# Performance work log

Measured on AMD Instinct MI355X. Metric: run time of the kernel, lower is better.

Reference implementation:

```python
"""Two layers of a hybrid diffusion / flow-matching trunk with parallel head groups
(multi-scale pooling | differential attention | chunked spatial-gating MLP) followed
by a dense SwiGLU FFN, adaLN-modulated by a conditioning vector, with the context
as an un-noised prefix that runs through the same layer weights.

Inputs
  x_prompt (BATCH, SEQ, D_MODEL)          context tokens of new requests (group i)
  x_sample (DEC_BATCH, DEC_SEQ, D_MODEL)  noisy latent tokens on a flattened GRID_W-wide grid (group ii)
  cache_k  (DEC_BATCH, DEPTH, PAST_LEN, N_HEADS, 2*QK_DIM)  cached context keys [k1 | k2] per layer
  cache_v  (DEC_BATCH, DEPTH, PAST_LEN, N_HEADS, V_DIM)     cached context values per layer
  c        (DEC_BATCH, D_MODEL)  conditioning of the latent requests
  c_ctx    (D_MODEL,)            learned constant conditioning of context tokens
  followed by the per-layer weights stacked on a leading DEPTH axis.
Output tuple
  (y_prompt    (BATCH, SEQ, D_MODEL),
   y_sample    (DEC_BATCH, DEC_SEQ, D_MODEL),
   new_cache_k (BATCH, DEPTH, SEQ, N_HEADS, 2*QK_DIM),
   new_cache_v (BATCH, DEPTH, SEQ, N_HEADS, V_DIM))
"""
import math
import jax, jax.numpy as jnp
from jax import lax
import numpy as np

D_MODEL = 1024
BATCH = 16
SEQ = 256
DEPTH = 2
DEC_BATCH = 8
DEC_SEQ = 1024
PAST_LEN = 256

GRID_W = 64
POOL_WINDOWS = (2, 4, 8, 16)
N_POOL_GROUPS = len(POOL_WINDOWS)
POOL_WIDTH = D_MODEL // 4
POOL_GROUP = POOL_WIDTH // N_POOL_GROUPS
ATTN_WIDTH = D_MODEL // 2
N_HEADS = 4
V_DIM = ATTN_WIDTH // N_HEADS
QK_DIM = V_DIM // 2
Q_BLOCK = 128
ROPE_BASE = 10000.0
ROPE_AXIS_DIM = QK_DIM // 2
CHUNK = 128
SGU_WIDTH = D_MODEL // 4
SGU_GROUPS = 4
SGU_GROUP_DIM = SGU_WIDTH // SGU_GROUPS
QK_WIDTH = N_HEADS * 2 * QK_DIM
IN_WIDTH = POOL_WIDTH + 2 * QK_WIDTH + ATTN_WIDTH + 2 * SGU_WIDTH
MIX_WIDTH = POOL_WIDTH + ATTN_WIDTH + SGU_WIDTH
SPLITS = (POOL_WIDTH, POOL_WIDTH + QK_WIDTH, POOL_WIDTH + 2 * QK_WIDTH,
          POOL_WIDTH + 2 * QK_WIDTH + ATTN_WIDTH)
D_FF = -(-8 * D_MODEL // (3 * 256)) * 256
N_MOD = 6
EPS = 1e-6


def rms_norm(x, g):
    xf = x.astype(jnp.float32)
    y = xf * lax.rsqrt(jnp.mean(xf * xf, axis=-1, keepdims=True) + EPS)
    return (y * g.astype(jnp.float32)).astype(x.dtype)


def layer_norm(x, g):
    xf = x.astype(jnp.float32)
    mu = jnp.mean(xf, axis=-1, keepdims=True)
    xc = xf - mu
    y = xc * lax.rsqrt(jnp.mean(xc * xc, axis=-1, keepdims=True) + EPS)
    return (y * g.astype(jnp.float32)).astype(x.dtype)


def ada_modulation(cond, w, b):
    m = jax.nn.silu(cond) @ w + b
    return jnp.split(m[:, None, :], N_MOD, axis=-1)


def multiscale_pool(x):
    L = x.shape[1]
    xf = x.astype(jnp.float32)
    cs = jnp.concatenate([jnp.zeros_like(xf[:, :1]), jnp.cumsum(xf, axis=1)], axis=1)
    t = np.arange(L)
    outs = []
    for g, w in enumerate(POOL_WINDOWS):
        lo = np.clip(t - w // 2, 0, L)
        hi = np.clip(t + w - w // 2, 0, L)
        sl = slice(g * POOL_GROUP, (g + 1) * POOL_GROUP)
        seg = cs[..., sl]
        cnt = jnp.asarray((hi - lo).astype(np.float32))[None, :, None]
        outs.append((seg[:, hi] - seg[:, lo]) / cnt - xf[..., sl])
    return jnp.concatenate(outs, axis=-1).astype(x.dtype)


def axial_rope_tables(L):
    n_rows = L // GRID_W
    rows = np.repeat(np.arange(n_rows), GRID_W).astype(np.float32)
    cols = np.tile(np.arange(GRID_W), n_rows).astype(np.float32)
    inv = 1.0 / (ROPE_BASE ** (np.arange(0, ROPE_AXIS_DIM, 2, dtype=np.float32) / ROPE_AXIS_DIM))
    ar, ac = rows[:, None] * inv[None], cols[:, None] * inv[None]
    return (jnp.asarray(np.cos(ar)), jnp.asarray(np.sin(ar)),
            jnp.asarray(np.cos(ac)), jnp.asarray(np.sin(ac)))


def _rotate(x, cos, sin):
    n = x.shape[-1] // 2
    x1, x2 = x[..., :n], x[..., n:]
    c, s = cos[None, :, None, :], sin[None, :, None, :]
    return jnp.concatenate([x1 * c - x2 * s, x2 * c + x1 * s], axis=-1)


def apply_axial_rope(x, cos_r, sin_r, cos_c, sin_c):
    xf = x.astype(jnp.float32)
    xr = _rotate(xf[..., :ROPE_AXIS_DIM], cos_r, sin_r)
    xc = _rotate(xf[..., ROPE_AXIS_DIM:], cos_c, sin_c)
    return jnp.concatenate([xr, xc], axis=-1).astype(x.dtype)


def diff_attention(q1, q2, k1, k2, v, lam):
    B, Lq = q1.shape[:2]
    nb = Lq // Q_BLOCK
    scale = QK_DIM ** -0.5

    def to_blocks(q):
        return q.reshape(B, nb, Q_BLOCK, N_HEADS, QK_DIM).transpose(1, 0, 2, 3, 4)

    def block(args):
        a1, a2 = args
        s1 = jnp.einsum('bqhd,bkhd->bhqk', a1, k1, preferred_element_type=jnp.float32) * scale
        s2 = jnp.einsum('bqhd,bkhd->bhqk', a2, k2, preferred_element_type=jnp.float32) * scale
        p = jax.nn.softmax(s1, axis=-1) - lam * jax.nn.softmax(s2, axis=-1)
        return jnp.einsum('bhqk,bkhe->bqhe', p.astype(v.dtype), v)

    out = lax.map(block, (to_blocks(q1), to_blocks(q2)))
    return out.transpose(1, 0, 2, 3, 4).reshape(B, Lq, N_HEADS, V_DIM)


def chunk_spatial_gating(uv, g_n, w_s, b_s):
    B, L, _ = uv.shape
    u, v = jnp.split(jax.nn.gelu(uv), 2, axis=-1)
    v = layer_norm(v, g_n).reshape(B, L // CHUNK, CHUNK, SGU_GROUPS, SGU_GROUP_DIM)
    v = jnp.einsum('gpq,bnqgc->bnpgc', w_s, v) + b_s.T[None, None, :, :, None]
    return u * v.reshape(B, L, SGU_WIDTH)


def setup_inputs(seed: int = 0) -> dict:
    key = jax.random.key(seed)
    ks = jax.random.split(key, 32)
    f32 = jnp.float32
    nrm = lambda k, shape, s: (jax.random.normal(k, shape, f32) * s)
    gain = lambda k, shape: 1.0 + 0.02 * jax.random.normal(k, shape, f32)
    return {
        "x_prompt": nrm(ks[0], (BATCH, SEQ, D_MODEL), 1.0),
        "x_sample": nrm(ks[1], (DEC_BATCH, DEC_SEQ, D_MODEL), 1.0),
        "cache_k": nrm(ks[2], (DEC_BATCH, DEPTH, PAST_LEN, N_HEADS, 2 * QK_DIM), 1.0),
        "cache_v": nrm(ks[3], (DEC_BATCH, DEPTH, PAST_LEN, N_HEADS, V_DIM), 1.0),
        "c": nrm(ks[4], (DEC_BATCH, D_MODEL), 1.0),
        "c_ctx": nrm(ks[5], (D_MODEL,), 1.0),
        "norm1_g": gain(ks[6], (DEPTH, D_MODEL)),
        "w_ada": nrm(ks[7], (DEPTH, D_MODEL, N_MOD * D_MODEL), 0.5 * D_MODEL ** -0.5),
        "b_ada": nrm(ks[8], (DEPTH, N_MOD * D_MODEL), 0.02),
        "w_in": nrm(ks[9], (DEPTH, D_MODEL, IN_WIDTH), D_MODEL ** -0.5),
        "w_pool": nrm(ks[10], (DEPTH, N_POOL_GROUPS, POOL_GROUP, POOL_GROUP), POOL_GROUP ** -0.5),
        "pool_scale": gain(ks[11], (DEPTH, POOL_WIDTH)),
        "lam_q1": nrm(ks[12], (DEPTH, QK_DIM), 0.1),
        "lam_k1": nrm(ks[13], (DEPTH, QK_DIM), 0.1),
        "lam_q2": nrm(ks[14], (DEPTH, QK_DIM), 0.1),
        "lam_k2": nrm(ks[15], (DEPTH, QK_DIM), 0.1),
        "subln_g": gain(ks[16], (DEPTH, V_DIM)),
        "sgu_norm_g": gain(ks[17], (DEPTH, SGU_WIDTH)),
        "w_sgu": nrm(ks[18], (DEPTH, SGU_GROUPS, CHUNK, CHUNK), CHUNK ** -0.5),
        "b_sgu": nrm(ks[19], (DEPTH, SGU_GROUPS, CHUNK), 0.02),
        "w_out": nrm(ks[20], (DEPTH, MIX_WIDTH, D_MODEL), MIX_WIDTH ** -0.5),
        "norm2_g": gain(ks[21], (DEPTH, D_MODEL)),
        "w_ffn_in": nrm(ks[22], (DEPTH, D_MODEL, 2 * D_FF), D_MODEL ** -0.5),
        "w_ffn_out": nrm(ks[23], (DEPTH, D_FF, D_MODEL), D_FF ** -0.5),
        "final_g": gain(ks[24], (D_MODEL,)),
    }


def reference(x_prompt, x_sample, cache_k, cache_v, c, c_ctx, norm1_g, w_ada, b_ada, w_in,
              w_pool, pool_scale, lam_q1, lam_k1, lam_q2, lam_k2, subln_g, sgu_norm_g,
              w_sgu, b_sgu, w_out, norm2_g, w_ffn_in, w_ffn_out, final_g):

    def layer(x, l, cond, rope, ctx_k, ctx_v):
        B, L, _ = x.shape
        sh1, sc1, g1, sh2, sc2, g2 = ada_modulation(cond, w_ada[l], b_ada[l])
        h = rms_norm(x, norm1_g[l]) * (1.0 + sc1) + sh1
        p_pool, p_q, p_k, p_v, p_uv = jnp.split(h @ w_in[l], SPLITS, axis=-1)

        pooled = multiscale_pool(p_pool).reshape(B, L, N_POOL_GROUPS, POOL_GROUP)
        y_a = jnp.einsum('blgc,gcd->blgd', pooled, w_pool[l]).reshape(B, L, POOL_WIDTH) * pool_scale[l]

        q = p_q.reshape(B, L, N_HEADS, 2, QK_DIM)
        k = p_k.reshape(B, L, N_HEADS, 2, QK_DIM)
        q1, q2, k1, k2 = q[..., 0, :], q[..., 1, :], k[..., 0, :], k[..., 1, :]
        if rope is not None:
            q1, q2, k1, k2 = (apply_axial_rope(t, *rope) for t in (q1, q2, k1, k2))
        k_cat = jnp.concatenate([k1, k2], axis=-1)
        v = p_v.reshape(B, L, N_HEADS, V_DIM)
        if ctx_k is not None:
            k_all = jnp.concatenate([ctx_k, k_cat], axis=1)
            v_all = jnp.concatenate([ctx_v, v], axis=1)
        else:
            k_all, v_all = k_cat, v
        lam_init = 0.8 - 0.6 * math.exp(-0.3 * l)
        lam = (jnp.exp(jnp.sum(lam_q1[l].astype(jnp.float32) * lam_k1[l].astype(jnp.float32)))
               - jnp.exp(jnp.sum(lam_q2[l].astype(jnp.float32) * lam_k2[l].astype(jnp.float32)))
               + lam_init)
        y_b = diff_attention(q1, q2, k_all[..., :QK_DIM], k_all[..., QK_DIM:], v_all, lam)
        y_b = (rms_norm(y_b, subln_g[l]) * (1.0 - lam_init)).reshape(B, L, ATTN_WIDTH)

        y_c = chunk_spatial_gating(p_uv, sgu_norm_g[l], w_sgu[l], b_sgu[l])

        y = jnp.concatenate([y_a, y_b, y_c], axis=-1) @ w_out[l]
        x = x + g1 * y
        h2 = rms_norm(x, norm2_g[l]) * (1.0 + sc2) + sh2
        gate, up = jnp.split(h2 @ w_ffn_in[l], 2, axis=-1)
        x = x + g2 * ((jax.nn.silu(gate) * up) @ w_ffn_out[l])
        return x, k_cat, v

    cond_ctx = c_ctx[None, :]
    xp = x_prompt
    ks_new, vs_new = [], []
    for l in range(DEPTH):
        xp, k_l, v_l = layer(xp, l, cond_ctx, None, None, None)
        ks_new.append(k_l)
        vs_new.append(v_l)
    y_prompt = rms_norm(xp, final_g)
    new_cache_k = jnp.stack(ks_new, axis=1)
    new_cache_v = jnp.stack(vs_new, axis=1)

    rope = axial_rope_tables(x_sample.shape[1])
    xs = x_sample
    for l in range(DEPTH):
        xs, _, _ = layer(xs, l, c, rope, cache_k[:, l], cache_v[:, l])
    y_sample = rms_norm(xs, final_g)

    return (y_prompt, y_sample, new_cache_k, new_cache_v)
```

## Files before the change

### kernel.hip

```cpp
#include <hip/hip_runtime.h>
#include <cstdio>
#include <cstdint>

#define LAS __attribute__((address_space(3)))
typedef unsigned short bf16;
typedef float f32x4 __attribute__((ext_vector_type(4)));
typedef unsigned u32x4 __attribute__((ext_vector_type(4)));
typedef unsigned u32x2 __attribute__((ext_vector_type(2)));

constexpr int D = 1024, MP = 4096, MS = 8192, M = MP + MS;
constexpr int LP = 256, LS = 1024, PAST = 256, LKS = PAST + LS;
constexpr int NIN = 2304, DFF = 2816, NMOD = 6 * D, NCOND = 9;
constexpr int NTHREADS = 512, NWAVES = 8;
constexpr float EPS = 1e-6f;
constexpr float QSCALE = 0.125f * 1.4426950408889634f;
constexpr int C_POOL = 0, C_Q = 256, C_K = 768, C_V = 1280, C_U = 1792, C_VG = 2048;
constexpr size_t OUT_YP = 0, OUT_YS = (size_t)MP * D, OUT_K = (size_t)M * D, OUT_V = OUT_K + (size_t)16 * 2 * 256 * 512;

constexpr size_t MiB = 1u << 20;
constexpr size_t WS_CTL = 0;
constexpr size_t WS_MOD = 1 * MiB;
constexpr size_t WS_ROPE = WS_MOD + 512 * 1024;
constexpr size_t WS_LAM = WS_ROPE + 16 * 1024;
constexpr size_t WS_WIN = 2 * MiB;
constexpr size_t WS_WOUT = WS_WIN + (size_t)2 * NIN * D * 2;
constexpr size_t WS_WF1 = WS_WOUT + (size_t)2 * D * D * 2;
constexpr size_t WS_WF2 = WS_WF1 + (size_t)2 * 2 * DFF * D * 2;
constexpr size_t WS_H = WS_WF2 + (size_t)2 * D * DFF * 2;
constexpr size_t WS_Q = WS_H + (size_t)M * D * 2;
constexpr size_t WS_KP = WS_Q + (size_t)M * 512 * 2;
constexpr size_t WS_KS = WS_KP + (size_t)16 * 256 * 512 * 2;
constexpr size_t WS_VTP = WS_KS + (size_t)8 * LKS * 512 * 2;
constexpr size_t WS_VTS = WS_VTP + (size_t)16 * 4 * 128 * 256 * 2;
constexpr size_t WS_PP = WS_VTS + (size_t)8 * 4 * 128 * LKS * 2;
constexpr size_t WS_U = WS_PP + (size_t)M * 256 * 2;
constexpr size_t WS_VG = WS_U + (size_t)M * 256 * 2;
constexpr size_t WS_MIX = WS_VG + (size_t)M * 256 * 2;
constexpr size_t WS_ACT = WS_MIX + (size_t)M * D * 2;
constexpr size_t WS_END = WS_ACT + (size_t)M * DFF * 2;
static_assert(WS_END <= 256 * MiB, "d_ws map exceeds 256 MiB");

constexpr int PHASE_LDS = 147456;
constexpr int LDSCTL_OFF = PHASE_LDS;
constexpr int LDS_BYTES = PHASE_LDS + 1024;
constexpr int CW_BAR = 4096;
constexpr size_t CTL_ZERO_BYTES = 65536;
#ifndef N_LAUNCHES
#define N_LAUNCHES 1
#endif

__device__ __forceinline__ unsigned f2bf(float f) { unsigned u = __builtin_bit_cast(unsigned, f); return (u + 0x7fffu + ((u >> 16) & 1u)) >> 16; }
__device__ __forceinline__ unsigned pk2(float lo, float hi) { return f2bf(lo) | (f2bf(hi) << 16); }
__device__ __forceinline__ float bf2f(unsigned b) { return __builtin_bit_cast(float, b << 16); }
__device__ __forceinline__ float bflo(unsigned w) { return __builtin_bit_cast(float, w << 16); }
__device__ __forceinline__ float bfhi(unsigned w) { return __builtin_bit_cast(float, w & 0xffff0000u); }
__device__ __forceinline__ float wave_sum(float v) {
#pragma unroll
    for (int o = 1; o < 64; o <<= 1) v += __shfl_xor(v, o);
    return v;
}
__device__ __forceinline__ float wave_max(float v) {
#pragma unroll
    for (int o = 1; o < 64; o <<= 1) v = fmaxf(v, __shfl_xor(v, o));
    return v;
}
__device__ __forceinline__ int perm16(int t) { return (t & ~12) | ((t & 4) << 1) | ((t & 8) >> 1); }
__device__ __forceinline__ float gelu_tanh(float x) {
    const float u = 0.7978845608028654f * (x + 0.044715f * x * x * x);
    const float e = __expf(2.0f * u);
    const float t = 1.0f - 2.0f / (e + 1.0f);
    return 0.5f * x * (1.0f + t);
}
__device__ __forceinline__ float silu_f(float x) { return x / (1.0f + __expf(-x)); }
__device__ __forceinline__ int cond_of_row(int m) { return m < MP ? 8 : ((m - MP) >> 10); }

struct Args {
    const float* in[25];
    float* out;
    unsigned char* ws;
    int ph_lo, ph_hi;
};

struct Frame {
    LAS unsigned char* lds;
    int tid, lane, wave;
};
// ... 580 lines not shown
    const int ka = l31 * KROW + (sm * 64 + hh * 8) * 2, va = KT_BYTES + l31 * VROW + hh * 16;
#pragma unroll 1
    for (int i = 0; i < nt; ++i) {
        LAS unsigned char* cur = lds + (i & 1) * STAGE;
        const bool more = (i + 1 < nt);
        if (more) { const bf16* k2 = kg + (size_t)(i + 1) * 64 * 512; const bf16* v2 = vg + (i + 1) * 64;
            sk0 = *(const u32x4*)(k2); sk1 = *(const u32x4*)(k2 + 64); sv0 = *(const u32x4*)(v2); sv1 = *(const u32x4*)(v2 + 32); }
        f32x16 s0, s1;
#pragma unroll
        for (int r = 0; r < 16; ++r) { s0[r] = 0.f; s1[r] = 0.f; }
#pragma unroll
        for (int ks = 0; ks < 4; ++ks) {
            const bf16x8 a0 = *(const LAS bf16x8*)(cur + ka + ks * 32), a1 = *(const LAS bf16x8*)(cur + ka + 32 * KROW + ks * 32);
            s0 = __builtin_amdgcn_mfma_f32_32x32x16_bf16(a0, qf[ks], s0, 0, 0, 0);
            s1 = __builtin_amdgcn_mfma_f32_32x32x16_bf16(a1, qf[ks], s1, 0, 0, 0);
        }
        float mx = fmaxf(s0[0], s1[0]);
#pragma unroll
        for (int r = 1; r < 16; ++r) mx = fmaxf(mx, fmaxf(s0[r], s1[r]));
        mx = fmaxf(mx, __shfl_xor(mx, 32));
        if (__any(mx > m_run)) {
            const float mn = fmaxf(m_run, mx), alpha = __builtin_amdgcn_exp2f(m_run - mn);
#pragma unroll
            for (int db = 0; db < 4; ++db)
#pragma unroll
                for (int r = 0; r < 16; ++r) o[db][r] *= alpha;
            l_run *= alpha; m_run = mn;
        }
        float ps = 0.f;
#pragma unroll
        for (int r = 0; r < 16; ++r) { s0[r] = __builtin_amdgcn_exp2f(s0[r] - m_run); s1[r] = __builtin_amdgcn_exp2f(s1[r] - m_run); ps += s0[r] + s1[r]; }
        l_run += ps;
        bf16x8 pf[4];
        pf[0] = pack8(s0, 0); pf[1] = pack8(s0, 8); pf[2] = pack8(s1, 0); pf[3] = pack8(s1, 8);
#pragma unroll
        for (int db = 0; db < 4; ++db)
#pragma unroll
            for (int st = 0; st < 4; ++st) {
                const bf16x8 a = *(const LAS bf16x8*)(cur + va + db * 32 * VROW + st * 32);
                o[db] = __builtin_amdgcn_mfma_f32_32x32x16_bf16(a, pf[st], o[db], 0, 0, 0);
            }
        if (more) { LAS unsigned char* nx = lds + ((i + 1) & 1) * STAGE;
            *(LAS u32x4*)(nx + kw) = sk0; *(LAS u32x4*)(nx + kw + 128) = sk1; *(LAS u32x4*)(nx + vw) = sv0; *(LAS u32x4*)(nx + vw + 64) = sv1; }
        __syncthreads();
    }
    const float ltot = l_run + __shfl_xor(l_run, 32);
    LAS float* X = (LAS float*)lds + qblk * 128 * 32;
    if (sm == 1) {
        const float sc = lam / ltot;
#pragma unroll
        for (int db = 0; db < 4; ++db)
#pragma unroll
            for (int r = 0; r < 16; ++r) X[(32 * db + (r & 3) + 8 * (r >> 2) + 4 * hh) * 32 + l31] = o[db][r] * sc;
    }
    __syncthreads();
    if (sm == 0) {
        const float sc = 1.0f / ltot; float ss = 0.f;
#pragma unroll
        for (int db = 0; db < 4; ++db)
#pragma unroll
            for (int r = 0; r < 16; ++r) { const float v = o[db][r] * sc - X[(32 * db + (r & 3) + 8 * (r >> 2) + 4 * hh) * 32 + l31]; o[db][r] = v; ss += v * v; }
        ss += __shfl_xor(ss, 32);
        const float rs = post / sqrtf(ss * (1.0f / 128.0f) + EPS);
        bf16* orow = MIXg + (size_t)(qblk * 32 + l31) * D + 4 * hh;
#pragma unroll
        for (int db = 0; db < 4; ++db)
#pragma unroll
            for (int g4 = 0; g4 < 4; ++g4) {
                const int d = 32 * db + 8 * g4;
                const f32x4 gv = *(const f32x4*)(subg + d + 4 * hh);
                const unsigned w0 = cvt_pk(o[db][4 * g4 + 0] * rs * gv.x, o[db][4 * g4 + 1] * rs * gv.y), w1 = cvt_pk(o[db][4 * g4 + 2] * rs * gv.z, o[db][4 * g4 + 3] * rs * gv.w);
                *(u32x2*)(orow + d) = (u32x2){w0, w1};
            }
    }
    __syncthreads();
}
}
namespace mx {
typedef short bf16x8 __attribute__((ext_vector_type(8)));
typedef float f32x16 __attribute__((ext_vector_type(16)));
__device__ __forceinline__ unsigned cvt_pk(float lo, float hi) { unsigned r; asm volatile("v_cvt_pk_bf16_f32 %0, %1, %2" : "=v"(r) : "v"(lo), "v"(hi)); return r; }
__device__ __forceinline__ bf16x8 pack8f(const f32x4 a, const f32x4 b) { u32x4 w; w.x = cvt_pk(a.x, a.y); w.y = cvt_pk(a.z, a.w); w.z = cvt_pk(b.x, b.y); w.w = cvt_pk(b.z, b.w); return __builtin_bit_cast(bf16x8, w); }
constexpr int VROW = 272;
__device__ __forceinline__ void sgu_unit(const Args& a, Frame& F, const int chunk, const int g, const float* gn, const float* wsg, const float* bsg) {
    LAS unsigned char* vt = F.lds;
    const bf16* VG = (const bf16*)(a.ws + WS_VG); const bf16* U = (const bf16*)(a.ws + WS_U); bf16* MIX = (bf16*)(a.ws + WS_MIX);
    const int m0 = chunk * 128, lane = F.lane, l31 = lane & 31, hh = lane >> 5;
    const f32x4 g4 = *(const f32x4*)(gn + 64 * g + 4 * (lane & 15));
#pragma unroll 4
    for (int i = 0; i < 16; ++i) {
        const int q = 16 * F.wave + i;
        const u32x2 w = *(const u32x2*)(VG + (size_t)(m0 + q) * 256 + 4 * lane);
        const float x0 = bflo(w.x), x1 = bfhi(w.x), x2 = bflo(w.y), x3 = bfhi(w.y);
        const float mean = wave_sum((x0 + x1) + (x2 + x3)) * (1.0f / 256.0f);
        const float d0 = x0 - mean, d1 = x1 - mean, d2 = x2 - mean, d3 = x3 - mean;
        const float var = wave_sum((d0 * d0 + d1 * d1) + (d2 * d2 + d3 * d3)) * (1.0f / 256.0f);
        const float r = 1.0f / sqrtf(var + EPS);
        if ((lane >> 4) == g) {
            const int c = 4 * (lane & 15);
            LAS bf16* dst = (LAS bf16*)(vt + c * VROW) + q;
            dst[0] = (bf16)f2bf(d0 * r * g4.x); dst[VROW / 2] = (bf16)f2bf(d1 * r * g4.y); dst[VROW] = (bf16)f2bf(d2 * r * g4.z); dst[3 * VROW / 2] = (bf16)f2bf(d3 * r * g4.w);
        }
    }
    __syncthreads();
    const int cb = F.wave & 1, pb = F.wave >> 1, p = 32 * pb + l31;
    f32x16 acc;
#pragma unroll
    for (int r = 0; r < 16; ++r) acc[r] = 0.f;
    const float* wrow = wsg + ((size_t)g * 128 + p) * 128 + 8 * hh;
    const LAS unsigned char* arow = vt + (32 * cb + l31) * VROW + 16 * hh;
#pragma unroll
    for (int ks = 0; ks < 8; ++ks) {
        const bf16x8 A = *(const LAS bf16x8*)(arow + 32 * ks);
        const bf16x8 B = pack8f(*(const f32x4*)(wrow + 16 * ks), *(const f32x4*)(wrow + 16 * ks + 4));
        acc = __builtin_amdgcn_mfma_f32_32x32x16_bf16(A, B, acc, 0, 0, 0);
    }
    const float bias = bsg[g * 128 + p];
    const bf16* urow = U + (size_t)(m0 + p) * 256 + 64 * g + 32 * cb + 4 * hh;
    bf16* orow = MIX + (size_t)(m0 + p) * D + 768 + 64 * g + 32 * cb + 4 * hh;
#pragma unroll
    for (int q4 = 0; q4 < 4; ++q4) {
        const u32x2 uw = *(const u32x2*)(urow + 8 * q4);
        const unsigned w0 = cvt_pk(bflo(uw.x) * (acc[4 * q4 + 0] + bias), bfhi(uw.x) * (acc[4 * q4 + 1] + bias));
        const unsigned w1 = cvt_pk(bflo(uw.y) * (acc[4 * q4 + 2] + bias), bfhi(uw.y) * (acc[4 * q4 + 3] + bias));
        *(u32x2*)(orow + 8 * q4) = (u32x2){w0, w1};
    }
    __syncthreads();
}
constexpr int QROW = 528;
__device__ __forceinline__ void pool_unit(const Args& a, Frame& F, const int unit, const bf16x8 (&bw)[4], const float ps) {
    LAS float* P = (LAS float*)F.lds;
    LAS unsigned char* Qb = F.lds + 48 * 256 * 4;
    const bf16* PP = (const bf16*)(a.ws + WS_PP); bf16* MIX = (bf16*)(a.ws + WS_MIX);
    const int m0 = unit * 32;
    const bool smp = m0 >= MP;
    const int L = smp ? LS : LP;
    const int t0 = smp ? ((m0 - MP) & 1023) : (m0 & 255);
    const int mseq = m0 - t0;
#pragma unroll 2
    for (int i = F.tid; i < 48 * 64; i += NTHREADS) {
        const int r = i >> 6, c4 = (i & 63) * 4, t = t0 - 8 + r;
        f32x4 v = {0.f, 0.f, 0.f, 0.f};
        if (t >= 0 && t < L) { const u32x2 w = *(const u32x2*)(PP + (size_t)(mseq + t) * 256 + c4); v = (f32x4){bflo(w.x), bfhi(w.x), bflo(w.y), bfhi(w.y)}; }
        *(LAS f32x4*)(P + r * 256 + c4) = v;
    }
    __syncthreads();
#pragma unroll 1
    for (int i = F.tid; i < 32 * 256; i += NTHREADS) {
        const int tt = i >> 8, c = i & 255, hw = 1 << (c >> 6);
        const int t = t0 + tt;
        int lo = t - hw; if (lo < 0) lo = 0;
        int hi = t + hw; if (hi > L) hi = L;
        float sacc = 0.f;
#pragma unroll 1
        for (int u = lo; u < hi; ++u) sacc += P[(u - t0 + 8) * 256 + c];
        *((LAS bf16*)(Qb + tt * QROW) + c) = (bf16)f2bf(sacc / (float)(hi - lo) - P[(tt + 8) * 256 + c]);
    }
    __syncthreads();
    const int g = F.wave >> 1, dblk = F.wave & 1, l31 = F.lane & 31, hh = F.lane >> 5;
    f32x16 acc;
#pragma unroll
    for (int r = 0; r < 16; ++r) acc[r] = 0.f;
#pragma unroll
    for (int ks = 0; ks < 4; ++ks) {
        const bf16x8 A = *(const LAS bf16x8*)(Qb + l31 * QROW + (64 * g + 16 * ks + 8 * hh) * 2);
        acc = __builtin_amdgcn_mfma_f32_32x32x16_bf16(A, bw[ks], acc, 0, 0, 0);
    }
    bf16* o = MIX + (size_t)m0 * D + 64 * g + 32 * dblk + l31;
#pragma unroll
    for (int r = 0; r < 16; ++r) o[(size_t)((r & 3) + 8 * (r >> 2) + 4 * hh) * D] = (bf16)f2bf(acc[r] * ps);
    __syncthreads();
}
}
__device__ __forceinline__ void mixer_phase(const Args& a, Frame& F, int l) {
    const int G = gridDim.x, c = blockIdx.x;
    const int v = (G % 8 == 0) ? (c % 8) * (G / 8) + c / 8 : c;
    const float lam = ((const float*)(a.ws + WS_LAM))[l];
    const float post = 1.0f - ((l == 0) ? 0.2f : (float)(0.8 - 0.6 * 0.7408182206817179));
    const float* subg = inp(F, 16) + l * 128;
    const bf16* Q = (const bf16*)(a.ws + WS_Q); bf16* MIX = (bf16*)(a.ws + WS_MIX);
#pragma unroll 1
    for (int u = v; u < 256; u += G) {
        const int bh = u >> 3, qb = u & 7, b = bh >> 2, h = bh & 3, m0 = MP + b * LS + qb * 128;
        fa::attn_unit(F.lds, Q + (size_t)m0 * 512 + h * 128, (const bf16*)(a.ws + WS_KS) + (size_t)b * LKS * 512 + h * 128, (const bf16*)(a.ws + WS_VTS) + (size_t)(b * 4 + h) * 128 * LKS, LKS,
                      MIX + (size_t)m0 * D + 256 + h * 128, subg, lam, post);
    }
    const bool g256 = (G == 256);
    int a_lo = v, a_hi = 128, a_st = G, s_lo = v, s_hi = 384, s_st = G, p_lo = v, p_hi = 384, p_st = G;
    if (g256) {
        if (v < 128) { a_lo = v; a_hi = v + 1; s_lo = v; s_hi = v + 1; p_lo = 0; p_hi = 0; }
        else { a_lo = 0; a_hi = 0; s_lo = 128 + 2 * (v - 128); s_hi = s_lo + 2; p_lo = 3 * (v - 128); p_hi = p_lo + 3; }
        a_st = 1; s_st = 1; p_st = 1;
    }
#pragma unroll 1
    for (int u = a_lo; u < a_hi; u += a_st) {
        const int bh = u >> 1, qb = u & 1, b = bh >> 2, h = bh & 3, m0 = b * LP + qb * 128;
        fa::attn_unit(F.lds, Q + (size_t)m0 * 512 + h * 128, (const bf16*)(a.ws + WS_KP) + (size_t)b * LP * 512 + h * 128, (const bf16*)(a.ws + WS_VTP) + (size_t)(b * 4 + h) * 128 * LP, LP,
                      MIX + (size_t)m0 * D + 256 + h * 128, subg, lam, post);
    }
    {
        const float* gn = inp(F, 17) + l * 256; const float* wsg = inp(F, 18) + (size_t)l * 4 * 128 * 128; const float* bsg = inp(F, 19) + l * 4 * 128;
#pragma unroll 1
        for (int u = s_lo; u < s_hi; u += s_st) mx::sgu_unit(a, F, u >> 2, u & 3, gn, wsg, bsg);
    }
    if (p_lo < p_hi) {
        const int g = F.wave >> 1, dblk = F.wave & 1, l31 = F.lane & 31, hh = F.lane >> 5;
        const float* wp = inp(F, 10) + (size_t)l * 4 * 64 * 64 + (size_t)g * 4096 + 32 * dblk + l31;
        mx::bf16x8 bw[4];
#pragma unroll
        for (int ks = 0; ks < 4; ++ks) {
            const float* q = wp + (size_t)(16 * ks + 8 * hh) * 64;
            bw[ks] = mx::pack8f((f32x4){q[0], q[64], q[128], q[192]}, (f32x4){q[256], q[320], q[384], q[448]});
        }
        const float ps = (inp(F, 11) + l * 256)[64 * g + 32 * dblk + l31];
#pragma unroll 1
        for (int u = p_lo; u < p_hi; u += p_st) mx::pool_unit(a, F, u, bw, ps);
    }
}

__device__ __forceinline__ void attn_ref(const Args& a, Frame& F, int l) {
    LAS float* wq = (LAS float*)F.lds + F.wave * (128 + 3 * LKS);
    LAS float* ws1 = wq + 128;
    LAS float* ws2 = ws1 + LKS;
    LAS float* wp = ws2 + LKS;
    const bf16* Q = (const bf16*)(a.ws + WS_Q);
    bf16* MIX = (bf16*)(a.ws + WS_MIX);
    const float lam = ((const float*)(a.ws + WS_LAM))[l];
    const float lam_init = (l == 0) ? 0.2f : (float)(0.8 - 0.6 * 0.7408182206817179);
    const float* subg = inp(F, 16) + l * 128;
    const int gw = blockIdx.x * NWAVES + F.wave, NGW = gridDim.x * NWAVES;
#pragma unroll 1
    for (int it = gw; it < M * 4; it += NGW) {
        const int m = it >> 2, h = it & 3;
        const bool smp = m >= MP;
        const int b = smp ? ((m - MP) >> 10) : (m >> 8);
        const int Lk = smp ? LKS : LP, nk = Lk >> 6;
        const bf16* Kb = smp ? (const bf16*)(a.ws + WS_KS) + (size_t)b * LKS * 512 + h * 128 : (const bf16*)(a.ws + WS_KP) + (size_t)b * LP * 512 + h * 128;
        const bf16* Vb = smp ? (const bf16*)(a.ws + WS_VTS) + (size_t)(b * 4 + h) * 128 * LKS : (const bf16*)(a.ws + WS_VTP) + (size_t)(b * 4 + h) * 128 * LP;
        wq[F.lane] = bf2f(Q[(size_t)m * 512 + h * 128 + F.lane]); wq[64 + F.lane] = bf2f(Q[(size_t)m * 512 + h * 128 + 64 + F.lane]);
        asm volatile("s_waitcnt lgkmcnt(0)" ::: "memory");
        float m1 = -1e30f, m2 = -1e30f;
#pragma unroll 1
        for (int kk = 0; kk < nk; ++kk) {
            const u32x4* kr = (const u32x4*)(Kb + (size_t)(kk * 64 + F.lane) * 512);
            float d1 = 0.f, d2 = 0.f;
#pragma unroll
            for (int c = 0; c < 8; ++c) {
                const u32x4 k1 = kr[c], k2 = kr[8 + c];
                const f32x4 qa = *(const LAS f32x4*)(wq + 8 * c), qb = *(const LAS f32x4*)(wq + 8 * c + 4);
                const f32x4 qc = *(const LAS f32x4*)(wq + 64 + 8 * c), qd = *(const LAS f32x4*)(wq + 64 + 8 * c + 4);
                d1 += qa.x * bflo(k1.x) + qa.y * bfhi(k1.x) + qa.z * bflo(k1.y) + qa.w * bfhi(k1.y) + qb.x * bflo(k1.z) + qb.y * bfhi(k1.z) + qb.z * bflo(k1.w) + qb.w * bfhi(k1.w);
                d2 += qc.x * bflo(k2.x) + qc.y * bfhi(k2.x) + qc.z * bflo(k2.y) + qc.w * bfhi(k2.y) + qd.x * bflo(k2.z) + qd.y * bfhi(k2.z) + qd.z * bflo(k2.w) + qd.w * bfhi(k2.w);
            }
            ws1[kk * 64 + F.lane] = d1; ws2[kk * 64 + F.lane] = d2;
            m1 = fmaxf(m1, d1); m2 = fmaxf(m2, d2);
        }
        m1 = wave_max(m1); m2 = wave_max(m2);
        asm volatile("s_waitcnt lgkmcnt(0)" ::: "memory");
        float l1 = 0.f, l2 = 0.f;
#pragma unroll 1
        for (int kk = 0; kk < nk; ++kk) {
            const float e1 = exp2f(ws1[kk * 64 + F.lane] - m1), e2 = exp2f(ws2[kk * 64 + F.lane] - m2);
            ws1[kk * 64 + F.lane] = e1; ws2[kk * 64 + F.lane] = e2; l1 += e1; l2 += e2;
        }
        l1 = wave_sum(l1); l2 = wave_sum(l2);
        const float i1 = 1.0f / l1, i2 = lam / l2;
        asm volatile("s_waitcnt lgkmcnt(0)" ::: "memory");
#pragma unroll 1
        for (int kk = 0; kk < nk; ++kk) wp[perm16(kk * 64 + F.lane)] = ws1[kk * 64 + F.lane] * i1 - ws2[kk * 64 + F.lane] * i2;
        asm volatile("s_waitcnt lgkmcnt(0)" ::: "memory");
        float o0 = 0.f, o1 = 0.f;
        const bf16* v0 = Vb + (size_t)F.lane * Lk; const bf16* v1 = Vb + (size_t)(64 + F.lane) * Lk;
#pragma unroll 2
        for (int p = 0; p < Lk; p += 8) {
            const u32x4 a0 = *(const u32x4*)(v0 + p), a1 = *(const u32x4*)(v1 + p);
            const f32x4 pa = *(const LAS f32x4*)(wp + p), pb = *(const LAS f32x4*)(wp + p + 4);
            o0 += pa.x * bflo(a0.x) + pa.y * bfhi(a0.x) + pa.z * bflo(a0.y) + pa.w * bfhi(a0.y) + pb.x * bflo(a0.z) + pb.y * bfhi(a0.z) + pb.z * bflo(a0.w) + pb.w * bfhi(a0.w);
            o1 += pa.x * bflo(a1.x) + pa.y * bfhi(a1.x) + pa.z * bflo(a1.y) + pa.w * bfhi(a1.y) + pb.x * bflo(a1.z) + pb.y * bfhi(a1.z) + pb.z * bflo(a1.w) + pb.w * bfhi(a1.w);
        }
        const float ss = wave_sum(o0 * o0 + o1 * o1);
        const float r = (1.0f / sqrtf(ss * (1.0f / 128.0f) + EPS)) * (1.0f - lam_init);
        MIX[(size_t)m * D + 256 + h * 128 + F.lane] = (bf16)f2bf(o0 * r * subg[F.lane]);
        MIX[(size_t)m * D + 256 + h * 128 + 64 + F.lane] = (bf16)f2bf(o1 * r * subg[64 + F.lane]);
        asm volatile("s_waitcnt lgkmcnt(0)" ::: "memory");
    }
}
// ... 77 lines not shown
            for (int q = 0; q < 128; ++q) acc += wr[q] * vn[q * 256 + c];
            const float u = bf2f(U[(size_t)(m0 + p) * 256 + c]);
            MIX[(size_t)(m0 + p) * D + 768 + c] = (bf16)f2bf(u * acc);
        }
    }
    __syncthreads();
}
__device__ __forceinline__ void final_phase(const Args& a, Frame& F) {
    const float* g = inp(F, 24);
    const int gw = blockIdx.x * NWAVES + F.wave, NGW = gridDim.x * NWAVES;
    for (int m = gw; m < M; m += NGW) {
        f32x4* xr = (f32x4*)(a.out + (size_t)m * D) + F.lane;
        f32x4 v[4]; float s = 0.f;
#pragma unroll
        for (int j = 0; j < 4; ++j) { v[j] = xr[64 * j]; s += (v[j].x * v[j].x + v[j].y * v[j].y) + (v[j].z * v[j].z + v[j].w * v[j].w); }
        const float rstd = 1.0f / sqrtf(wave_sum(s) * (1.0f / D) + EPS);
#pragma unroll
        for (int j = 0; j < 4; ++j) { const f32x4 gv = *(const f32x4*)(g + 4 * (64 * j + F.lane)); xr[64 * j] = (f32x4){v[j].x * rstd * gv.x, v[j].y * rstd * gv.y, v[j].z * rstd * gv.z, v[j].w * rstd * gv.w}; }
    }
}

#define XB_TMO      128
#define XB_XCNT(j)  (256  + 64 * (j))
#define XB_XSUB(j)  (1280 + 64 * (j))
#define XB_XGEN(j)  (2304 + 64 * (j))
#define XB_TOP      3328
#define XB_TOPGEN   3392
#define XCD_BAR_WORDS 3456
#define XB_SPIN_CAP (1u << 20)
__device__ __forceinline__ unsigned xb_ld(unsigned* p)              { return __hip_atomic_load(p, __ATOMIC_RELAXED, __HIP_MEMORY_SCOPE_AGENT); }
__device__ __forceinline__ unsigned xb_add(unsigned* p, unsigned v) { return __hip_atomic_fetch_add(p, v, __ATOMIC_RELAXED, __HIP_MEMORY_SCOPE_AGENT); }
__device__ __forceinline__ unsigned xb_xcc_id() { return (unsigned)__builtin_amdgcn_s_getreg((3 << 11) | 20) & 0xFu; }
#define XB_SPIN(cond, bar) do { unsigned _sp = 0; while (cond) { __builtin_amdgcn_s_sleep(1); \
    if ((++_sp & 255u) == 0u) { if (xb_ld(&(bar)[XB_TMO])) break; if (_sp > XB_SPIN_CAP) { atomicAdd(&(bar)[XB_TMO], 1u); break; } } } } while (0)
struct XcdBarrier { unsigned* bar; unsigned x; volatile LAS unsigned* st; };
__device__ __forceinline__ XcdBarrier xcd_barrier_post(unsigned* bar, volatile LAS unsigned* st) {
    XcdBarrier b; b.bar = bar; b.x = xb_xcc_id(); b.st = st;
    if (threadIdx.x == 0) (void)xb_add(&bar[XB_XCNT(b.x)], 1u);
    return b;
}
__device__ __forceinline__ void xcd_barrier_complete(unsigned* bar, unsigned x, unsigned& nloc, unsigned& nx) {
    const unsigned G = gridDim.x * gridDim.y * gridDim.z;
    unsigned sum, cnt, mine, sp = 0u;
    for (;;) {
        sum = 0u; cnt = 0u; mine = 0u;
#pragma unroll
        for (unsigned j = 0; j < 16; ++j) { const unsigned c = xb_ld(&bar[XB_XCNT(j)]); sum += c; cnt += (c > 0u) ? 1u : 0u; mine = (j == x) ? c : mine; }
        if (sum == G) break;
        __builtin_amdgcn_s_sleep(1);
        if ((++sp & 255u) == 0u) { if (xb_ld(&bar[XB_TMO])) break; if (sp > XB_SPIN_CAP) { atomicAdd(&bar[XB_TMO], 1u); break; } }
    }
    nloc = mine > 0u ? mine : 1u; nx = cnt > 0u ? cnt : 1u;
}
__device__ __forceinline__ void xcd_barrier(const XcdBarrier& b) {
    asm volatile("s_waitcnt vmcnt(0)" ::: "memory");
    __syncthreads();
    if (threadIdx.x == 0) {
        unsigned* bar = b.bar;
        __builtin_amdgcn_s_waitcnt(0);
        unsigned nloc = b.st[0], nx = b.st[1];
        if (nloc == 0u) { xcd_barrier_complete(bar, b.x, nloc, nx); b.st[0] = nloc; b.st[1] = nx; }
        const unsigned old = xb_add(&bar[XB_XSUB(b.x)], 1u);
        const unsigned gen = old / nloc;
        if (old + 1u == (gen + 1u) * nloc) {
            __builtin_amdgcn_fence(__ATOMIC_RELEASE, "agent");
            asm volatile("s_waitcnt vmcnt(0)" ::: "memory");
            const unsigned og = xb_add(&bar[XB_TOP], 1u);
            const unsigned tg = og / nx;
            if (og + 1u == (tg + 1u) * nx) xb_add(&bar[XB_TOPGEN], 1u);
            else XB_SPIN(xb_ld(&bar[XB_TOPGEN]) == tg, bar);
            __builtin_amdgcn_fence(__ATOMIC_ACQUIRE, "agent");
            xb_add(&bar[XB_XGEN(b.x)], 1u);
            asm volatile("s_waitcnt vmcnt(0)" ::: "memory");
        } else {
            XB_SPIN(xb_ld(&bar[XB_XGEN(b.x)]) == gen, bar);
            __builtin_amdgcn_fence(__ATOMIC_ACQUIRE, "agent");
            asm volatile("s_waitcnt vmcnt(0)" ::: "memory");
        }
    }
    __syncthreads();
}

constexpr int NPHASES = 16;
#ifndef REP_P0
#define REP_P0 1
#endif
#ifndef REP_NORM1
#define REP_NORM1 1
#endif
#ifndef REP_INPROJ
#define REP_INPROJ 1
#endif
#ifndef REP_MIX
#define REP_MIX 1
#endif
#ifndef REP_NORM2
#define REP_NORM2 1
#endif
#ifndef REP_FFN1
#define REP_FFN1 1
#endif
#ifndef REF_MIX
#define REF_MIX 0
#endif
#ifndef REF_GEMM
#define REF_GEMM 0
#endif
#ifndef PHMASK
#define PHMASK 0xFFFF
#endif
#define PHM(k) ((PHMASK >> (k)) & 1)
template <int l>
__device__ __forceinline__ void layer_phases(const Args& args, Frame& F, const XcdBarrier& bar, const int lo, const int hi) {
    constexpr int pb = 1 + 7 * l;
#define IN(k) (lo <= (k) && (k) < hi)
#define SEAM(k) do { if (N_LAUNCHES == 1 && IN(k) && IN((k) + 1)) xcd_barrier(bar); } while (0)

        if (IN(pb + 0)) for (int rep = 0; rep < REP_NORM1; ++rep) { if (PHM(1)) { norm_phase(args, F, l, 0); cache_phase(args, F, l); } }
        SEAM(pb + 0);
        if (IN(pb + 1)) for (int rep = 0; rep < REP_INPROJ; ++rep) { if (PHM(2)) {
#if REF_GEMM
            RefEpiIn E{&args, l}; ref_gemm<16, RefEpiIn>(F.lds, (const bf16*)(args.ws + WS_H), (const bf16*)(args.ws + WS_WIN) + (size_t)l * NIN * D, M, NIN, D, E);
#else
            pg8::Gemm g{(const bf16*)(args.ws + WS_H), (const bf16*)(args.ws + WS_WIN) + (size_t)l * NIN * D, M, NIN, D}; pg8::StaticOrder S; S.init(M, NIN, (int)gridDim.x, (int)blockIdx.x);
            pg8::EpiIn E{args.ws, args.out, l}; pg8::gemm_phase<pg8::EpiIn, pg8::StaticOrder, true, true>(F.lds, g, S, E);
#endif
        } }
        SEAM(pb + 1);
        if (IN(pb + 2)) for (int rep = 0; rep < REP_MIX; ++rep) {
#if REF_MIX
            attn_ref(args, F, l); __syncthreads(); pool_phase(args, F, l); sgu_ref(args, F, l);
#else
            mixer_phase(args, F, l);
#endif
        }
        SEAM(pb + 2);
        if (IN(pb + 3)) { if (PHM(4)) {
#if REF_GEMM
            RefEpiRes E{&args, &F, l, 2, l == 0 ? 1 : 0}; ref_gemm<16, RefEpiRes>(F.lds, (const bf16*)(args.ws + WS_MIX), (const bf16*)(args.ws + WS_WOUT) + (size_t)l * D * D, M, D, D, E);
#else
            pg8::Gemm g{(const bf16*)(args.ws + WS_MIX), (const bf16*)(args.ws + WS_WOUT) + (size_t)l * D * D, M, D, D}; pg8::StaticOrder S; S.init(M, D, (int)gridDim.x, (int)blockIdx.x);
            pg8::EpiRes E{inp(F, 0), inp(F, 1), args.out, (const float*)(args.ws + WS_MOD) + (size_t)l * NCOND * NMOD + 2 * D, l == 0 ? 1 : 0};
            pg8::gemm_phase<pg8::EpiRes, pg8::StaticOrder, true, true>(F.lds, g, S, E);
#endif
        } }
        SEAM(pb + 3);
        if (IN(pb + 4)) for (int rep = 0; rep < REP_NORM2; ++rep) { if (PHM(5)) norm_phase(args, F, l, 1); }
        SEAM(pb + 4);
        if (IN(pb + 5)) for (int rep = 0; rep < REP_FFN1; ++rep) { if (PHM(6)) {
#if REF_GEMM
            RefEpiSwiglu E{&args}; ref_gemm<64, RefEpiSwiglu>(F.lds, (const bf16*)(args.ws + WS_H), (const bf16*)(args.ws + WS_WF1) + (size_t)l * 2 * DFF * D, M, 2 * DFF, D, E);
#else
            pg8::Gemm g{(const bf16*)(args.ws + WS_H), (const bf16*)(args.ws + WS_WF1) + (size_t)l * 2 * DFF * D, M, 2 * DFF, D}; pg8::StaticOrder S; S.init(M, 2 * DFF, (int)gridDim.x, (int)blockIdx.x);
            pg8::EpiSwiglu E{(bf16*)(args.ws + WS_ACT)}; pg8::gemm_phase<pg8::EpiSwiglu, pg8::StaticOrder, true, true>(F.lds, g, S, E);
#endif
        } }
        SEAM(pb + 5);
        if (IN(pb + 6)) { if (PHM(7)) {
#if REF_GEMM
            RefEpiRes E{&args, &F, l, 5, 0}; ref_gemm<16, RefEpiRes>(F.lds, (const bf16*)(args.ws + WS_ACT), (const bf16*)(args.ws + WS_WF2) + (size_t)l * D * DFF, M, D, DFF, E);
#else
            pg8::Gemm g{(const bf16*)(args.ws + WS_ACT), (const bf16*)(args.ws + WS_WF2) + (size_t)l * D * DFF, M, D, DFF}; pg8::StaticOrder S; S.init(M, D, (int)gridDim.x, (int)blockIdx.x);
            pg8::EpiRes E{inp(F, 0), inp(F, 1), args.out, (const float*)(args.ws + WS_MOD) + (size_t)l * NCOND * NMOD + 5 * D, 0};
            pg8::gemm_phase<pg8::EpiRes, pg8::StaticOrder, true, true>(F.lds, g, S, E);
#endif
        } }
        SEAM(pb + 6);

#undef IN
#undef SEAM
}

__global__ void __launch_bounds__(NTHREADS, 2) mk_fwd(Args args) {
    extern __shared__ __attribute__((aligned(16))) unsigned char lds_raw[];
    Frame F;
    F.lds = (LAS unsigned char*)lds_raw;
    F.tid = threadIdx.x; F.lane = F.tid & 63; F.wave = __builtin_amdgcn_readfirstlane(F.tid >> 6);
    const int lo = args.ph_lo, hi = args.ph_hi;
    for (int u = F.tid; u < 256; u += NTHREADS) ((LAS unsigned*)(F.lds + LDSCTL_OFF))[u] = 0u;
    __syncthreads();
    if (F.tid < 25) ((LAS unsigned long long*)(F.lds + LDSCTL_OFF + 64))[F.tid] = (unsigned long long)args.in[F.tid];
    __syncthreads();
    XcdBarrier bar; bar.bar = (unsigned*)(args.ws + WS_CTL) + CW_BAR; bar.x = 0; bar.st = (volatile LAS unsigned*)(F.lds + LDSCTL_OFF) + 8;
    if (N_LAUNCHES == 1) bar = xcd_barrier_post((unsigned*)(args.ws + WS_CTL) + CW_BAR, (volatile LAS unsigned*)(F.lds + LDSCTL_OFF) + 8);
// ... 36 lines not shown
```

Before: 1.111 ms.

## Merge SGU groups per chunk, use sliding-window pooling, rebalance mixer work split

Each SGU unit now handles a whole 128-token chunk with all four groups. The layer norm of each row is computed once by four threads, instead of being redone by every group unit, and each wave computes four output blocks. The pooling unit replaces the per-output window loop with a running-sum sliding window and wider vectorised loads into LDS. The per-block assignment of attention, SGU and pool units in the 256-block grid is reshuffled to balance the new unit sizes. The costs are more registers per thread (a 64-float array and four accumulators), a one-pass variance formula that is less numerically exact, and a debug repeat macro for the attention loop.

```diff
diff --git a/kernel.hip b/kernel.hip
--- a/kernel.hip
+++ b/kernel.hip
@@ -2,6 +2,27 @@
 #include <cstdio>
 #include <cstdint>
 
+#ifndef REP_ATTN_BIG
+#define REP_ATTN_BIG 1
+#endif
+#ifndef REP_P0
+#define REP_P0 1
+#endif
+#ifndef REP_NORM1
+#define REP_NORM1 1
+#endif
+#ifndef REP_INPROJ
+#define REP_INPROJ 1
+#endif
+#ifndef REP_MIX
+#define REP_MIX 1
+#endif
+#ifndef REP_NORM2
+#define REP_NORM2 1
+#endif
+#ifndef REP_FFN1
+#define REP_FFN1 1
+#endif
 #define LAS __attribute__((address_space(3)))
 typedef unsigned short bf16;
 typedef float f32x4 __attribute__((ext_vector_type(4)));
@@ -748,48 +769,71 @@
 __device__ __forceinline__ unsigned cvt_pk(float lo, float hi) { unsigned r; asm volatile("v_cvt_pk_bf16_f32 %0, %1, %2" : "=v"(r) : "v"(lo), "v"(hi)); return r; }
 __device__ __forceinline__ bf16x8 pack8f(const f32x4 a, const f32x4 b) { u32x4 w; w.x = cvt_pk(a.x, a.y); w.y = cvt_pk(a.z, a.w); w.z = cvt_pk(b.x, b.y); w.w = cvt_pk(b.z, b.w); return __builtin_bit_cast(bf16x8, w); }
 constexpr int VROW = 272;
-__device__ __forceinline__ void sgu_unit(const Args& a, Frame& F, const int chunk, const int g, const float* gn, const float* wsg, const float* bsg) {
+__device__ __forceinline__ void sgu_unit(const Args& a, Frame& F, const int chunk, const float* gn, const float* wsg, const float* bsg) {
     LAS unsigned char* vt = F.lds;
     const bf16* VG = (const bf16*)(a.ws + WS_VG); const bf16* U = (const bf16*)(a.ws + WS_U); bf16* MIX = (bf16*)(a.ws + WS_MIX);
     const int m0 = chunk * 128, lane = F.lane, l31 = lane & 31, hh = lane >> 5;
-    const f32x4 g4 = *(const f32x4*)(gn + 64 * g + 4 * (lane & 15));
-#pragma unroll 4
-    for (int i = 0; i < 16; ++i) {
-        const int q = 16 * F.wave + i;
-        const u32x2 w = *(const u32x2*)(VG + (size_t)(m0 + q) * 256 + 4 * lane);
-        const float x0 = bflo(w.x), x1 = bfhi(w.x), x2 = bflo(w.y), x3 = bfhi(w.y);
-        const float mean = wave_sum((x0 + x1) + (x2 + x3)) * (1.0f / 256.0f);
-        const float d0 = x0 - mean, d1 = x1 - mean, d2 = x2 - mean, d3 = x3 - mean;
-        const float var = wave_sum((d0 * d0 + d1 * d1) + (d2 * d2 + d3 * d3)) * (1.0f / 256.0f);
+    {
+        const int q = F.tid >> 2, j = F.tid & 3;
+        const u32x4* src = (const u32x4*)(VG + (size_t)(m0 + q) * 256 + 64 * j);
+        u32x4 w[8];
+#pragma unroll
+        for (int i = 0; i < 8; ++i) w[i] = src[i];
+        float x[64]; float s1 = 0.f, s2 = 0.f;
+#pragma unroll
+        for (int i = 0; i < 8; ++i) {
+            x[8 * i + 0] = bflo(w[i].x); x[8 * i + 1] = bfhi(w[i].x); x[8 * i + 2] = bflo(w[i].y); x[8 * i + 3] = bfhi(w[i].y);
+            x[8 * i + 4] = bflo(w[i].z); x[8 * i + 5] = bfhi(w[i].z); x[8 * i + 6] = bflo(w[i].w); x[8 * i + 7] = bfhi(w[i].w);
+        }
+#pragma unroll
+        for (int i = 0; i < 64; ++i) { s1 += x[i]; s2 += x[i] * x[i]; }
+        s1 += __shfl_xor(s1, 1); s2 += __shfl_xor(s2, 1); s1 += __shfl_xor(s1, 2); s2 += __shfl_xor(s2, 2);
+        const float mean = s1 * (1.0f / 256.0f);
+        const float var = fmaxf(s2 * (1.0f / 256.0f) - mean * mean, 0.f);
         const float r = 1.0f / sqrtf(var + EPS);
-        if ((lane >> 4) == g) {
-            const int c = 4 * (lane & 15);
-            LAS bf16* dst = (LAS bf16*)(vt + c * VROW) + q;
-            dst[0] = (bf16)f2bf(d0 * r * g4.x); dst[VROW / 2] = (bf16)f2bf(d1 * r * g4.y); dst[VROW] = (bf16)f2bf(d2 * r * g4.z); dst[3 * VROW / 2] = (bf16)f2bf(d3 * r * g4.w);
-        }
-    }
-    __syncthreads();
-    const int cb = F.wave & 1, pb = F.wave >> 1, p = 32 * pb + l31;
-    f32x16 acc;
-#pragma unroll
-    for (int r = 0; r < 16; ++r) acc[r] = 0.f;
-    const float* wrow = wsg + ((size_t)g * 128 + p) * 128 + 8 * hh;
-    const LAS unsigned char* arow = vt + (32 * cb + l31) * VROW + 16 * hh;
+        const float* gp = gn + 64 * j;
+        LAS bf16* dst = (LAS bf16*)(vt + (64 * j) * VROW) + q;
+#pragma unroll
+        for (int i = 0; i < 16; ++i) {
+            const f32x4 g4 = *(const f32x4*)(gp + 4 * i);
+            dst[(4 * i + 0) * (VROW / 2)] = (bf16)f2bf((x[4 * i + 0] - mean) * r * g4.x);
+            dst[(4 * i + 1) * (VROW / 2)] = (bf16)f2bf((x[4 * i + 1] - mean) * r * g4.y);
+            dst[(4 * i + 2) * (VROW / 2)] = (bf16)f2bf((x[4 * i + 2] - mean) * r * g4.z);
+            dst[(4 * i + 3) * (VROW / 2)] = (bf16)f2bf((x[4 * i + 3] - mean) * r * g4.w);
+        }
+    }
+    __syncthreads();
+    const int g = F.wave >> 1, cb = F.wave & 1;
+    f32x16 acc[4];
+#pragma unroll
+    for (int pb = 0; pb < 4; ++pb)
+#pragma unroll
+        for (int r = 0; r < 16; ++r) acc[pb][r] = 0.f;
+    const LAS unsigned char* arow = vt + (64 * g + 32 * cb + l31) * VROW + 16 * hh;
+    const float* wrow = wsg + ((size_t)g * 128 + l31) * 128 + 8 * hh;
 #pragma unroll
     for (int ks = 0; ks < 8; ++ks) {
         const bf16x8 A = *(const LAS bf16x8*)(arow + 32 * ks);
-        const bf16x8 B = pack8f(*(const f32x4*)(wrow + 16 * ks), *(const f32x4*)(wrow + 16 * ks + 4));
-        acc = __builtin_amdgcn_mfma_f32_32x32x16_bf16(A, B, acc, 0, 0, 0);
-    }
-    const float bias = bsg[g * 128 + p];
-    const bf16* urow = U + (size_t)(m0 + p) * 256 + 64 * g + 32 * cb + 4 * hh;
-    bf16* orow = MIX + (size_t)(m0 + p) * D + 768 + 64 * g + 32 * cb + 4 * hh;
-#pragma unroll
-    for (int q4 = 0; q4 < 4; ++q4) {
-        const u32x2 uw = *(const u32x2*)(urow + 8 * q4);
-        const unsigned w0 = cvt_pk(bflo(uw.x) * (acc[4 * q4 + 0] + bias), bfhi(uw.x) * (acc[4 * q4 + 1] + bias));
-        const unsigned w1 = cvt_pk(bflo(uw.y) * (acc[4 * q4 + 2] + bias), bfhi(uw.y) * (acc[4 * q4 + 3] + bias));
-        *(u32x2*)(orow + 8 * q4) = (u32x2){w0, w1};
+#pragma unroll
+        for (int pb = 0; pb < 4; ++pb) {
+            const float* wq = wrow + (size_t)pb * 32 * 128 + 16 * ks;
+            const bf16x8 B = pack8f(*(const f32x4*)(wq), *(const f32x4*)(wq + 4));
+            acc[pb] = __builtin_amdgcn_mfma_f32_32x32x16_bf16(A, B, acc[pb], 0, 0, 0);
+        }
+    }
+#pragma unroll
+    for (int pb = 0; pb < 4; ++pb) {
+        const int p = 32 * pb + l31;
+        const float bias = bsg[g * 128 + p];
+        const bf16* urow = U + (size_t)(m0 + p) * 256 + 64 * g + 32 * cb + 4 * hh;
+        bf16* orow = MIX + (size_t)(m0 + p) * D + 768 + 64 * g + 32 * cb + 4 * hh;
+#pragma unroll
+        for (int q4 = 0; q4 < 4; ++q4) {
+            const u32x2 uw = *(const u32x2*)(urow + 8 * q4);
+            const unsigned w0 = cvt_pk(bflo(uw.x) * (acc[pb][4 * q4 + 0] + bias), bfhi(uw.x) * (acc[pb][4 * q4 + 1] + bias));
+            const unsigned w1 = cvt_pk(bflo(uw.y) * (acc[pb][4 * q4 + 2] + bias), bfhi(uw.y) * (acc[pb][4 * q4 + 3] + bias));
+            *(u32x2*)(orow + 8 * q4) = (u32x2){w0, w1};
+        }
     }
     __syncthreads();
 }
@@ -803,24 +847,33 @@
     const int L = smp ? LS : LP;
     const int t0 = smp ? ((m0 - MP) & 1023) : (m0 & 255);
     const int mseq = m0 - t0;
-#pragma unroll 2
-    for (int i = F.tid; i < 48 * 64; i += NTHREADS) {
-        const int r = i >> 6, c4 = (i & 63) * 4, t = t0 - 8 + r;
-        f32x4 v = {0.f, 0.f, 0.f, 0.f};
-        if (t >= 0 && t < L) { const u32x2 w = *(const u32x2*)(PP + (size_t)(mseq + t) * 256 + c4); v = (f32x4){bflo(w.x), bfhi(w.x), bflo(w.y), bfhi(w.y)}; }
-        *(LAS f32x4*)(P + r * 256 + c4) = v;
-    }
-    __syncthreads();
-#pragma unroll 1
-    for (int i = F.tid; i < 32 * 256; i += NTHREADS) {
-        const int tt = i >> 8, c = i & 255, hw = 1 << (c >> 6);
-        const int t = t0 + tt;
-        int lo = t - hw; if (lo < 0) lo = 0;
-        int hi = t + hw; if (hi > L) hi = L;
+    {
+        u32x4 w[3];
+#pragma unroll
+        for (int k = 0; k < 3; ++k) { const int ch = F.tid + 512 * k, r = ch >> 5, c8 = (ch & 31) * 8, t = t0 - 8 + r;
+            w[k] = (u32x4){0u, 0u, 0u, 0u};
+            if (t >= 0 && t < L) w[k] = *(const u32x4*)(PP + (size_t)(mseq + t) * 256 + c8); }
+#pragma unroll
+        for (int k = 0; k < 3; ++k) { const int ch = F.tid + 512 * k, r = ch >> 5, c8 = (ch & 31) * 8;
+            *(LAS f32x4*)(P + r * 256 + c8) = (f32x4){bflo(w[k].x), bfhi(w[k].x), bflo(w[k].y), bfhi(w[k].y)};
+            *(LAS f32x4*)(P + r * 256 + c8 + 4) = (f32x4){bflo(w[k].z), bfhi(w[k].z), bflo(w[k].w), bfhi(w[k].w)}; }
+    }
+    __syncthreads();
+    {
+        const int c = F.tid & 255, half = F.tid >> 8, hw = 1 << (c >> 6);
+        const LAS float* Pc = P + c;
+        const int r0 = 16 * half + 8;
         float sacc = 0.f;
-#pragma unroll 1
-        for (int u = lo; u < hi; ++u) sacc += P[(u - t0 + 8) * 256 + c];
-        *((LAS bf16*)(Qb + tt * QROW) + c) = (bf16)f2bf(sacc / (float)(hi - lo) - P[(tt + 8) * 256 + c]);
+#pragma unroll
+        for (int u = -8; u < 8; ++u) { const float v = Pc[(r0 + u) * 256]; sacc += (u >= -hw && u < hw) ? v : 0.f; }
+#pragma unroll
+        for (int k = 0; k < 16; ++k) {
+            const int tt = 16 * half + k, t = t0 + tt;
+            const int lo = (t - hw < 0) ? 0 : t - hw, hi = (t + hw > L) ? L : t + hw;
+            const float ctr = Pc[(tt + 8) * 256];
+            *((LAS bf16*)(Qb + tt * QROW) + c) = (bf16)f2bf(sacc * __builtin_amdgcn_rcpf((float)(hi - lo)) - ctr);
+            sacc += Pc[(tt + 8 + hw) * 256] - Pc[(tt + 8 - hw) * 256];
+        }
     }
     __syncthreads();
     const int g = F.wave >> 1, dblk = F.wave & 1, l31 = F.lane & 31, hh = F.lane >> 5;
@@ -846,16 +899,19 @@
     const float* subg = inp(F, 16) + l * 128;
     const bf16* Q = (const bf16*)(a.ws + WS_Q); bf16* MIX = (bf16*)(a.ws + WS_MIX);
 #pragma unroll 1
+    for (int rep = 0; rep < REP_ATTN_BIG; ++rep)
+#pragma unroll 1
     for (int u = v; u < 256; u += G) {
         const int bh = u >> 3, qb = u & 7, b = bh >> 2, h = bh & 3, m0 = MP + b * LS + qb * 128;
         fa::attn_unit(F.lds, Q + (size_t)m0 * 512 + h * 128, (const bf16*)(a.ws + WS_KS) + (size_t)b * LKS * 512 + h * 128, (const bf16*)(a.ws + WS_VTS) + (size_t)(b * 4 + h) * 128 * LKS, LKS,
                       MIX + (size_t)m0 * D + 256 + h * 128, subg, lam, post);
     }
     const bool g256 = (G == 256);
-    int a_lo = v, a_hi = 128, a_st = G, s_lo = v, s_hi = 384, s_st = G, p_lo = v, p_hi = 384, p_st = G;
+    int a_lo = v, a_hi = 128, a_st = G, s_lo = v, s_hi = 96, s_st = G, p_lo = v, p_hi = 384, p_st = G;
     if (g256) {
-        if (v < 128) { a_lo = v; a_hi = v + 1; s_lo = v; s_hi = v + 1; p_lo = 0; p_hi = 0; }
-        else { a_lo = 0; a_hi = 0; s_lo = 128 + 2 * (v - 128); s_hi = s_lo + 2; p_lo = 3 * (v - 128); p_hi = p_lo + 3; }
+        if (v < 128) { a_lo = v; a_hi = v + 1; s_lo = 0; s_hi = 0; p_lo = v; p_hi = v + 1; }
+        else if (v < 224) { a_lo = 0; a_hi = 0; s_lo = v - 128; s_hi = s_lo + 1; p_lo = 128 + 2 * (v - 128); p_hi = p_lo + 2; }
+        else { a_lo = 0; a_hi = 0; s_lo = 0; s_hi = 0; p_lo = 320 + 2 * (v - 224); p_hi = p_lo + 2; }
         a_st = 1; s_st = 1; p_st = 1;
     }
 #pragma unroll 1
@@ -867,7 +923,7 @@
     {
         const float* gn = inp(F, 17) + l * 256; const float* wsg = inp(F, 18) + (size_t)l * 4 * 128 * 128; const float* bsg = inp(F, 19) + l * 4 * 128;
 #pragma unroll 1
-        for (int u = s_lo; u < s_hi; u += s_st) mx::sgu_unit(a, F, u >> 2, u & 3, gn, wsg, bsg);
+        for (int u = s_lo; u < s_hi; u += s_st) mx::sgu_unit(a, F, u, gn, wsg, bsg);
     }
     if (p_lo < p_hi) {
         const int g = F.wave >> 1, dblk = F.wave & 1, l31 = F.lane & 31, hh = F.lane >> 5;
@@ -1111,24 +1167,6 @@
 }
 
 constexpr int NPHASES = 16;
-#ifndef REP_P0
-#define REP_P0 1
-#endif
-#ifndef REP_NORM1
-#define REP_NORM1 1
-#endif
-#ifndef REP_INPROJ
-#define REP_INPROJ 1
-#endif
-#ifndef REP_MIX
-#define REP_MIX 1
-#endif
-#ifndef REP_NORM2
-#define REP_NORM2 1
-#endif
-#ifndef REP_FFN1
-#define REP_FFN1 1
-#endif
 #ifndef REF_MIX
 #define REF_MIX 0
 #endif
```

Result: faster. 1.027 ms (-7.5%).
